# Optimization experiments

Hardware: AMD Instinct MI355X
Metric: run time of the kernel (lower is better)

Reference implementation:

```python
"""Two-layer hybrid bidirectional encoder trunk applied to two request groups that share one set of weights.

Inputs: x_prompt (BATCH, SEQ, D_MODEL), x_sample (DEC_BATCH, DEC_SEQ, D_MODEL), learned meta tokens
(N_META, D_MODEL) and per-layer weights (stacked over layers of the same kind).
Outputs: (y_prompt (BATCH, SEQ, D_MODEL), y_sample (DEC_BATCH, DEC_SEQ, D_MODEL)).
N_META learned meta tokens are prepended to every sequence and dropped from the output.
Even layers: multi-head latent attention (A) and a short gated convolution (B) as parallel head groups
sharing one input projection and one output projection.
Odd layers: grouped-query attention (C) with per-head QK RMSNorm and 2-D axial rotary positions.
Every layer: x + Mixer(RMSNorm(x)), then x + SwiGLU(RMSNorm(x)). All mixing is bidirectional.
"""
import jax
import jax.numpy as jnp
from jax import lax
import numpy as np

D_MODEL = 1024
BATCH = 8
SEQ = 4096
DEPTH = 2
DEC_BATCH = 16
DEC_SEQ = 4096

N_META = 16
GRID_W = 64
Q_BLOCK = 128
RMS_EPS = 1e-6
ROPE_THETA = 10000.0

MLA_HEADS = 4
MLA_Q_RANK = 384
MLA_KV_RANK = 256
MLA_NOPE = 128
MLA_ROPE = 64
MLA_V = 128
MLA_QK = MLA_NOPE + MLA_ROPE
CONV_DIM = D_MODEL // 2
CONV_WIDTH = 3
IN0_SPLITS = (MLA_Q_RANK, MLA_KV_RANK, MLA_ROPE, CONV_DIM, CONV_DIM, CONV_DIM)
IN0_DIM = MLA_Q_RANK + MLA_KV_RANK + MLA_ROPE + 3 * CONV_DIM
MIX0_DIM = MLA_HEADS * MLA_V + CONV_DIM

GQA_Q_HEADS = 8
GQA_KV_HEADS = 2
GQA_GROUP = GQA_Q_HEADS // GQA_KV_HEADS
GQA_HEAD_DIM = 128
AXIAL_DIM = GQA_HEAD_DIM // 2
IN1_DIM = (GQA_Q_HEADS + 2 * GQA_KV_HEADS) * GQA_HEAD_DIM
MIX1_DIM = GQA_Q_HEADS * GQA_HEAD_DIM

FFN_HIDDEN = ((8 * D_MODEL + 3 * 256 - 1) // (3 * 256)) * 256
N_EVEN = (DEPTH + 1) // 2
N_ODD = DEPTH // 2


def rms_norm(x, g):
    xf = x.astype(jnp.float32)
    y = xf * lax.rsqrt(jnp.mean(xf * xf, axis=-1, keepdims=True) + RMS_EPS)
    return (y * g.astype(jnp.float32)).astype(x.dtype)


def rope_freqs(dim):
    return ROPE_THETA ** (-jnp.arange(0, dim, 2, dtype=jnp.float32) / dim)


def rotate(x, ang):
    half = x.shape[-1] // 2
    ang = ang.reshape((ang.shape[0],) + (1,) * (x.ndim - 3) + (half,))
    cos, sin = jnp.cos(ang), jnp.sin(ang)
    xf = x.astype(jnp.float32)
    x1, x2 = xf[..., :half], xf[..., half:]
    return jnp.concatenate([x1 * cos - x2 * sin, x2 * cos + x1 * sin], axis=-1).astype(x.dtype)


def line_angles(n_total):
    pos = jnp.arange(n_total, dtype=jnp.float32)
    return pos[:, None] * rope_freqs(MLA_ROPE)[None, :]


def axial_angles(n_tok):
    rows = n_tok // GRID_W
    row_idx = jnp.repeat(jnp.arange(rows, dtype=jnp.float32), GRID_W)
    col_idx = jnp.tile(jnp.arange(GRID_W, dtype=jnp.float32), rows)
    f = rope_freqs(AXIAL_DIM)
    meta = jnp.zeros((N_META, AXIAL_DIM // 2), jnp.float32)
    ang_r = jnp.concatenate([meta, row_idx[:, None] * f[None, :]], axis=0)
    ang_c = jnp.concatenate([meta, col_idx[:, None] * f[None, :]], axis=0)
    return ang_r, ang_c


def dense_bidir_attention(q, k, v):
    scale = q.shape[-1] ** -0.5

    def attend(qb):
        s = jnp.einsum('bqhgd,bkhd->bhgqk', qb, k, preferred_element_type=jnp.float32) * scale
        p = jax.nn.softmax(s, axis=-1).astype(v.dtype)
        return jnp.einsum('bhgqk,bkhd->bqhgd', p, v)

    b, n_total = q.shape[0], q.shape[1]
    n_tok = n_total - N_META
    n_blk = n_tok // Q_BLOCK
    out_meta = attend(q[:, :N_META])
    q_blocks = jnp.moveaxis(q[:, N_META:].reshape((b, n_blk, Q_BLOCK) + q.shape[2:]), 1, 0)
    out_blocks = lax.map(attend, q_blocks)
    out_tok = jnp.moveaxis(out_blocks, 0, 1).reshape((b, n_tok) + out_blocks.shape[3:])
    return jnp.concatenate([out_meta, out_tok], axis=1)


def mla_conv_mixer(h, w_in, q_a_g, kv_a_g, w_uq, w_ukv, q_g, k_g, conv_w, w_out):
    b, n_total, _ = h.shape
    z = h @ w_in
    c_q, c_kv, k_r, g_b, g_c, u = jnp.split(z, np.cumsum(IN0_SPLITS)[:-1].tolist(), axis=-1)
    q = (rms_norm(c_q, q_a_g) @ w_uq).reshape(b, n_total, MLA_HEADS, MLA_QK)
    kv = (rms_norm(c_kv, kv_a_g) @ w_ukv).reshape(b, n_total, MLA_HEADS, MLA_NOPE + MLA_V)
    k_nope, v = kv[..., :MLA_NOPE], kv[..., MLA_NOPE:]
    k_rope = jnp.broadcast_to(k_r[:, :, None, :], (b, n_total, MLA_HEADS, MLA_ROPE))
    k = jnp.concatenate([k_nope, k_rope], axis=-1)
    q = rms_norm(q, q_g)
    k = rms_norm(k, k_g)
    ang = line_angles(n_total)
    q = jnp.concatenate([q[..., :MLA_NOPE], rotate(q[..., MLA_NOPE:], ang)], axis=-1)
    k = jnp.concatenate([k[..., :MLA_NOPE], rotate(k[..., MLA_NOPE:], ang)], axis=-1)
    attn = dense_bidir_attention(q[:, :, :, None, :], k, v).reshape(b, n_total, MLA_HEADS * MLA_V)
    cu = g_c * u
    pad = (CONV_WIDTH - 1) // 2
    cu_p = jnp.pad(cu, ((0, 0), (pad, pad), (0, 0)))
    conv = cu_p[:, 0:n_total] * conv_w[0]
    for j in range(1, CONV_WIDTH):
        conv = conv + cu_p[:, j:j + n_total] * conv_w[j]
    y_conv = g_b * conv
    return jnp.concatenate([attn, y_conv], axis=-1) @ w_out


def gqa_axial_mixer(h, w_qkv, q_g, k_g, w_out):
    b, n_total, _ = h.shape
    qd = GQA_Q_HEADS * GQA_HEAD_DIM
    kd = GQA_KV_HEADS * GQA_HEAD_DIM
    qkv = h @ w_qkv
    q = qkv[..., :qd].reshape(b, n_total, GQA_KV_HEADS, GQA_GROUP, GQA_HEAD_DIM)
    k = qkv[..., qd:qd + kd].reshape(b, n_total, GQA_KV_HEADS, GQA_HEAD_DIM)
    v = qkv[..., qd + kd:].reshape(b, n_total, GQA_KV_HEADS, GQA_HEAD_DIM)
    q = rms_norm(q, q_g)
    k = rms_norm(k, k_g)
    ang_r, ang_c = axial_angles(n_total - N_META)
    q = jnp.concatenate([rotate(q[..., :AXIAL_DIM], ang_r), rotate(q[..., AXIAL_DIM:], ang_c)], axis=-1)
    k = jnp.concatenate([rotate(k[..., :AXIAL_DIM], ang_r), rotate(k[..., AXIAL_DIM:], ang_c)], axis=-1)
    o = dense_bidir_attention(q, k, v).reshape(b, n_total, MIX1_DIM)
    return o @ w_out


def swiglu(h, w1, w3, w2):
    return (jax.nn.silu(h @ w1) * (h @ w3)) @ w2


def trunk(x, meta_tokens, mix_norm_g, ffn_norm_g, mla_w_in, mla_q_a_g, mla_kv_a_g, mla_w_uq,
          mla_w_ukv, mla_q_g, mla_k_g, conv_w, even_w_out, gqa_w_qkv, gqa_q_g, gqa_k_g,
          odd_w_out, ffn_w1, ffn_w3, ffn_w2):
    b = x.shape[0]
    meta = jnp.broadcast_to(meta_tokens.astype(x.dtype)[None], (b, N_META, D_MODEL))
    h = jnp.concatenate([meta, x], axis=1)
    for l in range(DEPTH):
        i = l // 2
        hn = rms_norm(h, mix_norm_g[l])
        if l % 2 == 0:
            h = h + mla_conv_mixer(hn, mla_w_in[i], mla_q_a_g[i], mla_kv_a_g[i], mla_w_uq[i],
                                   mla_w_ukv[i], mla_q_g[i], mla_k_g[i], conv_w[i], even_w_out[i])
        else:
            h = h + gqa_axial_mixer(hn, gqa_w_qkv[i], gqa_q_g[i], gqa_k_g[i], odd_w_out[i])
        h = h + swiglu(rms_norm(h, ffn_norm_g[l]), ffn_w1[l], ffn_w3[l], ffn_w2[l])
    return h[:, N_META:]


def setup_inputs(seed: int = 0) -> dict:
    key = jax.random.key(seed)
    ks = jax.random.split(key, 22)

    def dense(k, shape, fan_in):
        return jax.random.normal(k, shape, jnp.float32) * fan_in ** -0.5

    def gain(k, shape):
        return 1.0 + 0.02 * jax.random.normal(k, shape, jnp.float32)

    return {
        'x_prompt': jax.random.normal(ks[0], (BATCH, SEQ, D_MODEL), jnp.float32),
        'x_sample': jax.random.normal(ks[1], (DEC_BATCH, DEC_SEQ, D_MODEL), jnp.float32),
        'meta_tokens': jax.random.normal(ks[2], (N_META, D_MODEL), jnp.float32),
        'mix_norm_g': gain(ks[3], (DEPTH, D_MODEL)),
        'ffn_norm_g': gain(ks[4], (DEPTH, D_MODEL)),
        'mla_w_in': dense(ks[5], (N_EVEN, D_MODEL, IN0_DIM), D_MODEL),
        'mla_q_a_g': gain(ks[6], (N_EVEN, MLA_Q_RANK)),
        'mla_kv_a_g': gain(ks[7], (N_EVEN, MLA_KV_RANK)),
        'mla_w_uq': dense(ks[8], (N_EVEN, MLA_Q_RANK, MLA_HEADS * MLA_QK), MLA_Q_RANK),
        'mla_w_ukv': dense(ks[9], (N_EVEN, MLA_KV_RANK, MLA_HEADS * (MLA_NOPE + MLA_V)), MLA_KV_RANK),
        'mla_q_g': gain(ks[10], (N_EVEN, MLA_QK)),
        'mla_k_g': gain(ks[11], (N_EVEN, MLA_QK)),
        'conv_w': dense(ks[12], (N_EVEN, CONV_WIDTH, CONV_DIM), CONV_WIDTH),
        'even_w_out': dense(ks[13], (N_EVEN, MIX0_DIM, D_MODEL), MIX0_DIM),
        'gqa_w_qkv': dense(ks[14], (N_ODD, D_MODEL, IN1_DIM), D_MODEL),
        'gqa_q_g': gain(ks[15], (N_ODD, GQA_HEAD_DIM)),
        'gqa_k_g': gain(ks[16], (N_ODD, GQA_HEAD_DIM)),
        'odd_w_out': dense(ks[17], (N_ODD, MIX1_DIM, D_MODEL), MIX1_DIM),
        'ffn_w1': dense(ks[18], (DEPTH, D_MODEL, FFN_HIDDEN), D_MODEL),
        'ffn_w3': dense(ks[19], (DEPTH, D_MODEL, FFN_HIDDEN), D_MODEL),
        'ffn_w2': dense(ks[20], (DEPTH, FFN_HIDDEN, D_MODEL), FFN_HIDDEN),
    }


def reference(x_prompt, x_sample, meta_tokens, mix_norm_g, ffn_norm_g, mla_w_in, mla_q_a_g,
              mla_kv_a_g, mla_w_uq, mla_w_ukv, mla_q_g, mla_k_g, conv_w, even_w_out, gqa_w_qkv,
              gqa_q_g, gqa_k_g, odd_w_out, ffn_w1, ffn_w3, ffn_w2):
    y_prompt = trunk(x_prompt, meta_tokens, mix_norm_g, ffn_norm_g, mla_w_in, mla_q_a_g, mla_kv_a_g,
                     mla_w_uq, mla_w_ukv, mla_q_g, mla_k_g, conv_w, even_w_out, gqa_w_qkv, gqa_q_g,
                     gqa_k_g, odd_w_out, ffn_w1, ffn_w3, ffn_w2)
    y_sample = trunk(x_sample, meta_tokens, mix_norm_g, ffn_norm_g, mla_w_in, mla_q_a_g, mla_kv_a_g,
                     mla_w_uq, mla_w_ukv, mla_q_g, mla_k_g, conv_w, even_w_out, gqa_w_qkv, gqa_q_g,
                     gqa_k_g, odd_w_out, ffn_w1, ffn_w3, ffn_w2)
    return (y_prompt, y_sample)
```

## Files before the change

### kernel.hip

```cpp
#include <hip/hip_runtime.h>
#include <hip/hip_cooperative_groups.h>
#include <cstdio>
#include <cstring>
namespace cg = cooperative_groups;

#define DI __device__ __forceinline__
typedef unsigned short u16;
using bf16x8   = __attribute__((ext_vector_type(8))) short;
using f32x16   = __attribute__((ext_vector_type(16))) float;
using f32x4    = __attribute__((ext_vector_type(4))) float;
using f32x2    = __attribute__((ext_vector_type(2))) float;
using u32x4    = __attribute__((ext_vector_type(4))) unsigned;
using u32x2    = __attribute__((ext_vector_type(2))) unsigned;
using bf16x2_t = __attribute__((ext_vector_type(2))) __bf16;

constexpr int NTHREADS = 512;
constexpr int DM = 1024, NSEQ = 24, NMETA = 16, SEQ = 4096, L = SEQ + NMETA, LP = 4160, T = NSEQ * L;
constexpr int IN0 = 2240, FFN = 2816;
constexpr float EPS = 1e-6f;

constexpr size_t MiB = 1024 * 1024;
constexpr size_t OFF_W = 0, OFF_HM = 48 * MiB, OFF_R1 = 50 * MiB, OFF_R2 = 243 * MiB, OFF_R3 = 665 * MiB;
constexpr size_t W_IN = 0, W_UQ = W_IN + (size_t)2304 * 1024, W_UKV = W_UQ + 768 * 384, W_OUT0 = W_UKV + 1024 * 256,
                 W_QKV = W_OUT0 + 1024 * 1024, W_OUT1 = W_QKV + 1536 * 1024, W_13 = W_OUT1 + 1024 * 1024,
// ... 153 lines not shown
  PG8_WAIT_V(6); PG8_BAR;
  for (;;) {
    const bool has_next = S.next(ui + 1, nxt);
    const char* nA = has_next ? (const char*)g.A + (size_t)nxt.pm * tstep : cA; const char* nB = has_next ? (const char*)g.Bt + (size_t)nxt.pn * tstep : cB;
#pragma nounroll
    for (int t = 0; t < nt; t += 2) {
      const bool last = (t == nt - 2);
      const char* a1 = cA + (size_t)(t + 1) * kstep;
      const char* a2 = last ? nA : cA + (size_t)(t + 2) * kstep; const char* b2 = last ? nB : cB + (size_t)(t + 2) * kstep;
      const char* a3 = a2 + kstep; const char* b3 = b2 + kstep;
      PG8_LDB(B0, 0, 0); PG8_SCHED; PG8_LDA(At, 0, 0); PG8_STAGE(PG8_SA(1, 1), a1 + hstep, voffA);
      PG8_WAIT_L(8); PG8_BAR; PG8_WAIT_L(0); PG8_MMA(0, 0, At, B0); PG8_BAR; PG8_SCHED;
      PG8_LDB(B1, 0, 1); PG8_STAGE(PG8_SB(0, 0), b2, voffB);
      PG8_BAR; PG8_WAIT_L(0); PG8_MMA(0, 1, At, B1); PG8_BAR;
      PG8_LDA(At, 0, 1); PG8_STAGE(PG8_SA(0, 0), a2, voffA);
      PG8_BAR; PG8_WAIT_L(0); PG8_MMA(1, 0, At, B0); PG8_BAR; PG8_SCHED;
      PG8_STAGE(PG8_SB(0, 1), b2 + hstep, voffB);
      PG8_WAIT_V(6); PG8_BAR; PG8_MMA(1, 1, At, B1); PG8_BAR;
      PG8_LDB(B0, 1, 0); PG8_SCHED; PG8_LDA(At, 1, 0); PG8_STAGE(PG8_SA(0, 1), a2 + hstep, voffA);
      PG8_WAIT_L(8); PG8_BAR; PG8_WAIT_L(0); PG8_MMA(0, 0, At, B0); PG8_BAR; PG8_SCHED;
      PG8_LDB(B1, 1, 1); PG8_STAGE(PG8_SB(1, 0), b3, voffB);
      PG8_BAR; PG8_WAIT_L(0); PG8_MMA(0, 1, At, B1); PG8_BAR;
      PG8_LDA(At, 1, 1); PG8_STAGE(PG8_SA(1, 0), a3, voffA);
      PG8_BAR; PG8_WAIT_L(0); PG8_MMA(1, 0, At, B0); PG8_BAR; PG8_SCHED;
      PG8_STAGE(PG8_SB(1, 1), b3 + hstep, voffB);
      PG8_WAIT_V(6); PG8_BAR; PG8_MMA(1, 1, At, B1); PG8_BAR;
    }
    E(acc, cur, wr, wc, fr, fq);
    if (!has_next) break;
#pragma unroll
    for (int a = 0; a < 2; ++a)
#pragma unroll
      for (int b = 0; b < 2; ++b)
#pragma unroll
        for (int m = 0; m < 4; ++m)
#pragma unroll
          for (int n = 0; n < 2; ++n) acc[a][b][m][n] = (f32x4){0.f, 0.f, 0.f, 0.f};
    cur = nxt; cA = nA; cB = nB; ++ui;
  }
  PG8_WAIT_V(0);
  if (wr == 0) PG8_BAR;
  PG8_BAR;
#undef PG8_SA
#undef PG8_SB
#undef PG8_STAGE
#undef PG8_LDA
#undef PG8_LDB
#undef PG8_MMA
#undef PG8_WAIT_V
#undef PG8_WAIT_L
#undef PG8_BAR
#undef PG8_SCHED
}
}

constexpr int TQ = NSEQ * SEQ;
constexpr int TP = 98816;
constexpr int SMEM_BYTES = pg8::STAGE_BYTES + 16;
typedef const f32x4 (&AccRef)[2][2][4][2];
DI u32x4 pack8v(f32x4 a, f32x4 b) { return u32x4{cvtpk(a[0], a[1]), cvtpk(a[2], a[3]), cvtpk(b[0], b[1]), cvtpk(b[2], b[3])}; }

DI int vt_pos(int p) { return (p & ~12) | ((p & 4) << 1) | ((p & 8) >> 1); }
#define EPI_ROWS_BEGIN() \
  _Pragma("unroll") for (int ai = 0; ai < 2; ++ai) { if (u.pm * 256 + ai * 128 >= T) continue;
#define EPI_ROWS_END() }

struct EpiStore {
  u16* out; int ldc; int nvalid;
  DI void operator()(AccRef acc, const pg8::Unit& u, int wr, int wc, int fr, int fq) const {
    const int row0 = u.pm * 256 + wr * 64 + fr, col0 = u.pn * 256 + wc * 32 + 8 * fq;
    EPI_ROWS_BEGIN()
#pragma unroll
      for (int m = 0; m < 4; ++m) {
        u16* rp = out + (size_t)(row0 + ai * 128 + m * 16) * ldc + col0;
#pragma unroll
        for (int bj = 0; bj < 2; ++bj)
          if (col0 + bj * 128 < nvalid) *(u32x4*)(rp + bj * 128) = pack8v(acc[ai][bj][m][0], acc[ai][bj][m][1]);
      }
    EPI_ROWS_END()
  }
};
constexpr int ZLD = 1728;
struct EpiZ {
  u16* z;
  DI void operator()(AccRef acc, const pg8::Unit& u, int wr, int wc, int fr, int fq) const {
    const int row0 = u.pm * 256 + wr * 64 + fr;
    EPI_ROWS_BEGIN()
#pragma unroll
      for (int m = 0; m < 4; ++m) {
        u16* rp = z + (size_t)(row0 + ai * 128 + m * 16) * ZLD;
        if (u.pn < 5) {
          const int col0 = u.pn * 256 + wc * 32 + 8 * fq;
#pragma unroll
          for (int bj = 0; bj < 2; ++bj)
            if (col0 + bj * 128 < 1216) *(u32x4*)(rp + col0 + bj * 128) = pack8v(acc[ai][bj][m][0], acc[ai][bj][m][1]);
        } else {
          const int col0 = 1216 + (u.pn - 5) * 128 + wc * 32 + 8 * fq;
          *(u32x4*)(rp + col0) = pack8v(acc[ai][0][m][0] * acc[ai][1][m][0], acc[ai][0][m][1] * acc[ai][1][m][1]);
        }
      }
    EPI_ROWS_END()
  }
};
struct EpiKV0 {
  u16* kn; u16* vt;
  DI void operator()(AccRef acc, const pg8::Unit& u, int wr, int wc, int fr, int fq) const {
    const int row0 = u.pm * 256 + wr * 64 + fr, w0 = wc * 32 + 8 * fq, head = u.pn;
    EPI_ROWS_BEGIN()
#pragma unroll
      for (int m = 0; m < 4; ++m) {
        const int row = row0 + ai * 128 + m * 16;
        const int s = row / L, p = row - s * L;
        *(u32x4*)(kn + (size_t)row * 512 + head * 128 + w0) = pack8v(acc[ai][0][m][0], acc[ai][0][m][1]);
        u16* vp = vt + (size_t)((s * 4 + head) * 128 + w0) * LP + vt_pos(p);
#pragma unroll
        for (int n = 0; n < 2; ++n)
#pragma unroll
          for (int e = 0; e < 4; ++e) vp[(size_t)(4 * n + e) * LP] = f2bf(acc[ai][1][m][n][e]);
        asm volatile("" ::: "memory");
      }
    EPI_ROWS_END()
  }
};
struct EpiQKV1 {
  u16* qk; u16* vt; const float* ss;
  DI void operator()(AccRef acc, const pg8::Unit& u, int wr, int wc, int fr, int fq) const {
    const int row0 = u.pm * 256 + wr * 64 + fr, w0 = wc * 32 + 8 * fq;
    EPI_ROWS_BEGIN()
      float rs[4];
#pragma unroll
      for (int m = 0; m < 4; ++m) rs[m] = ss[row0 + ai * 128 + m * 16];
#pragma unroll
      for (int m = 0; m < 4; ++m) rs[m] = rsqrtf(rs[m] * (1.f / DM) + EPS);
#pragma unroll
      for (int m = 0; m < 4; ++m) {
        const int row = row0 + ai * 128 + m * 16;
        if (u.pn < 5) {
#pragma unroll
          for (int bj = 0; bj < 2; ++bj)
            *(u32x4*)(qk + (size_t)row * 1280 + u.pn * 256 + bj * 128 + w0) = pack8v(acc[ai][bj][m][0] * rs[m], acc[ai][bj][m][1] * rs[m]);
        } else {
          const int s = row / L, p = row - s * L;
#pragma unroll
          for (int bj = 0; bj < 2; ++bj) {
            u16* vp = vt + (size_t)((s * 2 + bj) * 128 + w0) * LP + vt_pos(p);
#pragma unroll
            for (int n = 0; n < 2; ++n)
#pragma unroll
              for (int e = 0; e < 4; ++e) vp[(size_t)(4 * n + e) * LP] = f2bf(acc[ai][bj][m][n][e] * rs[m]);
          }
          asm volatile("" ::: "memory");
        }
      }
    EPI_ROWS_END()
  }
};
template <int MODE>
struct EpiRes {
  Params P; const u16* hsrc; u16* hdst; float* ss;
  DI void operator()(AccRef acc, const pg8::Unit& u, int wr, int wc, int fr, int fq) const {
    const int row0 = u.pm * 256 + wr * 64 + fr, col0 = u.pn * 256 + wc * 32 + 8 * fq;
    EPI_ROWS_BEGIN()
      f32x4 r[4][2][2];
      if constexpr (MODE == 0) {
#pragma unroll
        for (int m = 0; m < 4; ++m) {
          const float* src = xrow(P, row0 + ai * 128 + m * 16) + col0;
#pragma unroll
          for (int bj = 0; bj < 2; ++bj) { r[m][bj][0] = *(const f32x4*)(src + bj * 128); r[m][bj][1] = *(const f32x4*)(src + bj * 128 + 4); }
        }
      } else {
        u32x4 rb[4][2];
#pragma unroll
        for (int m = 0; m < 4; ++m)
#pragma unroll
          for (int bj = 0; bj < 2; ++bj) {
            const int rr = row0 + ai * 128 + m * 16;
            const int sr = (MODE == 3) ? rr + NMETA * ((rr >> 12) + 1) : rr;
            rb[m][bj] = *(const u32x4*)(hsrc + (size_t)sr * DM + col0 + bj * 128);
          }
#pragma unroll
        for (int m = 0; m < 4; ++m)
#pragma unroll
          for (int bj = 0; bj < 2; ++bj) {
            r[m][bj][0] = f32x4{bf_lo(rb[m][bj][0]), bf_hi(rb[m][bj][0]), bf_lo(rb[m][bj][1]), bf_hi(rb[m][bj][1])};
            r[m][bj][1] = f32x4{bf_lo(rb[m][bj][2]), bf_hi(rb[m][bj][2]), bf_lo(rb[m][bj][3]), bf_hi(rb[m][bj][3])};
          }
      }
#pragma unroll
      for (int m = 0; m < 4; ++m) {
        const int row = row0 + ai * 128 + m * 16;
        if constexpr (MODE == 4) {
          float* dst = P.out + (size_t)row * DM + col0;
#pragma unroll
          for (int bj = 0; bj < 2; ++bj) {
            *(f32x4*)(dst + bj * 128) = r[m][bj][0] + acc[ai][bj][m][0];
            *(f32x4*)(dst + bj * 128 + 4) = r[m][bj][1] + acc[ai][bj][m][1];
          }
        } else if constexpr (MODE == 2) {
          const int s = row / L, p = row - s * L;
          if (p >= NMETA) {
            float* dst = P.out + ((size_t)s * SEQ + (p - NMETA)) * DM + col0;
#pragma unroll
            for (int bj = 0; bj < 2; ++bj) {
              *(f32x4*)(dst + bj * 128) = r[m][bj][0] + acc[ai][bj][m][0];
              *(f32x4*)(dst + bj * 128 + 4) = r[m][bj][1] + acc[ai][bj][m][1];
            }
          }
        } else {
          float s2 = 0.f;
#pragma unroll
          for (int bj = 0; bj < 2; ++bj) {
            const f32x4 r0 = r[m][bj][0] + acc[ai][bj][m][0], r1 = r[m][bj][1] + acc[ai][bj][m][1];
            *(u32x4*)(hdst + (size_t)row * DM + col0 + bj * 128) = pack8v(r0, r1);
            s2 += r0[0] * r0[0] + r0[1] * r0[1] + r0[2] * r0[2] + r0[3] * r0[3] + r1[0] * r1[0] + r1[1] * r1[1] + r1[2] * r1[2] + r1[3] * r1[3];
          }
          s2 += __shfl_xor(s2, 16);
          s2 += __shfl_xor(s2, 32);
          if (fq == 0) atomicAdd(ss + row, s2);
        }
      }
    EPI_ROWS_END()
  }
};
struct EpiSwiglu {
  u16* act; const float* ss;
  DI void operator()(AccRef acc, const pg8::Unit& u, int wr, int wc, int fr, int fq) const {
    const int row0 = u.pm * 256 + wr * 64 + fr, col0 = u.pn * 128 + wc * 32 + 8 * fq;
    EPI_ROWS_BEGIN()
      float rs[4];
#pragma unroll
      for (int m = 0; m < 4; ++m) rs[m] = ss[row0 + ai * 128 + m * 16];
#pragma unroll
      for (int m = 0; m < 4; ++m) rs[m] = rsqrtf(rs[m] * (1.f / DM) + EPS);
#pragma unroll
      for (int m = 0; m < 4; ++m) {
        const int row = row0 + ai * 128 + m * 16;
        const float ne = rs[m] * -1.4426950408889634f, r2 = rs[m] * rs[m];
        f32x4 y[2];
#pragma unroll
        for (int n = 0; n < 2; ++n)
#pragma unroll
          for (int e = 0; e < 4; ++e) {
            const float a = acc[ai][0][m][n][e], b = acc[ai][1][m][n][e];
            y[n][e] = a * b * r2 * __builtin_amdgcn_rcpf(1.f + __builtin_amdgcn_exp2f(a * ne));
          }
        *(u32x4*)(act + (size_t)row * FFN + col0) = pack8v(y[0], y[1]);
      }
    EPI_ROWS_END()
  }
};
template <class Epi>
DI void run_gemm(char* smem, const u16* A, const u16* Bt, int N, int K, const Epi& E, int shift, const int wv, const int M = TP) {
  pg8::Gemm g{A, Bt, M, N, K};
  pg8::StaticOrder S; S.init(M, N, (int)gridDim.x, (int)((obid() + shift) % gridDim.x));
  pg8::gemm_phase<Epi>((PG8_LAS unsigned char*)smem, g, S, E, wv);
}

DI void e1_phase(const Params& P, const u16* __restrict__ z, u16* __restrict__ cqn, u16* __restrict__ ckvn, u16* __restrict__ kr,
                 u16* __restrict__ mix, const int wv) {
  const int tid_ = otid(wv), wave = tid_ >> 6, lane = tid_ & 63;
  for (int t = obid() * 8 + wave; t < T; t += gridDim.x * 8) {
    const u16* zr = z + (size_t)t * ZLD;
    const int s = t / L, p = t - s * L;
    float f[8], o[8];
    {
      float ss = 0.f;
      if (lane < 48) { unpack8(*(const u32x4*)(zr + lane * 8), f);
#pragma unroll
        for (int e = 0; e < 8; ++e) ss += f[e] * f[e]; }
      ss = wave_sum(ss);
      const float r = rsqrtf(ss * (1.f / 384.f) + EPS);
      if (lane < 48) {
#pragma unroll
        for (int e = 0; e < 8; ++e) o[e] = f[e] * r * P.q_a_g[lane * 8 + e];
        *(u32x4*)(cqn + (size_t)t * 384 + lane * 8) = pack8(o);
      }
    }
    {
      float ss = 0.f;
      if (lane < 32) { unpack8(*(const u32x4*)(zr + 384 + lane * 8), f);
#pragma unroll
        for (int e = 0; e < 8; ++e) ss += f[e] * f[e]; }
      ss = wave_sum(ss);
      const float r = rsqrtf(ss * (1.f / 256.f) + EPS);
      if (lane < 32) {
#pragma unroll
        for (int e = 0; e < 8; ++e) o[e] = f[e] * r * P.kv_a_g[lane * 8 + e];
        *(u32x4*)(ckvn + (size_t)t * 256 + lane * 8) = pack8(o);
      }
    }
    if (lane < 8) *(u32x4*)(kr + (size_t)t * 64 + lane * 8) = *(const u32x4*)(zr + 640 + lane * 8);
    {
      const int c0 = lane * 8;
      float gb[8], a[8], cv[8];
      unpack8(*(const u32x4*)(zr + 704 + c0), gb);
      unpack8(*(const u32x4*)(zr + 1216 + c0), a);
#pragma unroll
      for (int e = 0; e < 8; ++e) cv[e] = P.conv_w[512 + c0 + e] * a[e];
      if (p > 0) {
        unpack8(*(const u32x4*)(zr - ZLD + 1216 + c0), a);
#pragma unroll
        for (int e = 0; e < 8; ++e) cv[e] += P.conv_w[c0 + e] * a[e];
      }
      if (p < L - 1) {
        unpack8(*(const u32x4*)(zr + ZLD + 1216 + c0), a);
#pragma unroll
        for (int e = 0; e < 8; ++e) cv[e] += P.conv_w[1024 + c0 + e] * a[e];
      }
#pragma unroll
      for (int e = 0; e < 8; ++e) o[e] = gb[e] * cv[e];
      *(u32x4*)(mix + (size_t)t * DM + 512 + c0) = pack8(o);
    }
  }
}

DI void zero_vt_pad(u16* vt, int rows, const int wv) {
  const u32x4 zz = {0u, 0u, 0u, 0u};
  for (int idx = obid() * NTHREADS + otid(wv); idx < rows * 6; idx += gridDim.x * NTHREADS) {
    const int row = idx / 6, c = idx - row * 6;
    *(u32x4*)(vt + (size_t)row * LP + L + c * 8) = zz;
  }
}

constexpr float LOG2_THETA = 13.287712379549449f;
constexpr float INV_2PI = 0.15915494309189535f;
DI void rope_sc(float pos, int j, float& sn, float& cs) {
  const float fr = exp2f(-(float)j * (LOG2_THETA / 32.f));
  float tr = pos * fr * INV_2PI;
  tr -= floorf(tr);
  sn = __builtin_amdgcn_sinf(tr);
  cs = __builtin_amdgcn_cosf(tr);
}

DI void e2_phase(const Params& P, const u16* __restrict__ qpre, const u16* __restrict__ knpre, const u16* __restrict__ kr,
                 u16* __restrict__ Qo, u16* __restrict__ Ko, const int wv) {
  const int tid_ = otid(wv), wave = tid_ >> 6, lane = tid_ & 63, hd = lane >> 4, i = lane & 15;
  for (int t = obid() * 8 + wave; t < T; t += gridDim.x * 8) {
    const int s = t / L, p = t - s * L;
    float sn[2], cs[2];
    rope_sc((float)p, 2 * i, sn[0], cs[0]); rope_sc((float)p, 2 * i + 1, sn[1], cs[1]);
#pragma unroll
    for (int which = 0; which < 2; ++which) {
      float nf[8], x1[2], x2[2];
      const float* gg = which ? P.k_g0 : P.q_g0;
      if (which == 0) {
        const u16* src = qpre + (size_t)t * 768 + hd * 192;
        unpack8(*(const u32x4*)(src + 8 * i), nf);
        const unsigned a = *(const unsigned*)(src + 128 + 2 * i), b = *(const unsigned*)(src + 160 + 2 * i);
        x1[0] = bf_lo(a); x1[1] = bf_hi(a); x2[0] = bf_lo(b); x2[1] = bf_hi(b);
      } else {
        unpack8(*(const u32x4*)(knpre + (size_t)t * 512 + hd * 128 + 8 * i), nf);
        const unsigned a = *(const unsigned*)(kr + (size_t)t * 64 + 2 * i), b = *(const unsigned*)(kr + (size_t)t * 64 + 32 + 2 * i);
        x1[0] = bf_lo(a); x1[1] = bf_hi(a); x2[0] = bf_lo(b); x2[1] = bf_hi(b);
      }
      float ss = x1[0] * x1[0] + x1[1] * x1[1] + x2[0] * x2[0] + x2[1] * x2[1];
#pragma unroll
      for (int e = 0; e < 8; ++e) ss += nf[e] * nf[e];
      ss = sum16(ss);
      const float r = rsqrtf(ss * (1.f / 192.f) + EPS);
#pragma unroll
      for (int e = 0; e < 8; ++e) nf[e] = nf[e] * r * gg[8 * i + e];
      float o1[2], o2[2];
#pragma unroll
      for (int e = 0; e < 2; ++e) {
        const float a = x1[e] * r * gg[128 + 2 * i + e], b = x2[e] * r * gg[160 + 2 * i + e];
        o1[e] = a * cs[e] - b * sn[e];
        o2[e] = b * cs[e] + a * sn[e];
      }
      if (which == 0) {
        constexpr float CQ = 0.07216878364870322f * 1.4426950408889634f;
#pragma unroll
        for (int e = 0; e < 8; ++e) nf[e] *= CQ;
        o1[0] *= CQ; o1[1] *= CQ; o2[0] *= CQ; o2[1] *= CQ;
      }
// ... 413 lines not shown
struct XcdBarrier { unsigned* bar; unsigned x; volatile LAS3 unsigned* st; };
DI XcdBarrier xcd_barrier_post(unsigned* bar, volatile LAS3 unsigned* st) {
  XcdBarrier b; b.bar = bar; b.x = xb_xcc_id(); b.st = st;
  if (threadIdx.x == 0) (void)xb_add(&bar[XB_XCNT(b.x)], 1u);
  return b;
}
DI void xcd_barrier_complete(unsigned* bar, unsigned x, unsigned& nloc, unsigned& nx) {
  const unsigned G = gridDim.x * gridDim.y * gridDim.z;
  unsigned sum, cnt, mine, sp = 0u;
  for (;;) {
    sum = 0u; cnt = 0u; mine = 0u;
#pragma unroll
    for (unsigned j = 0; j < 16; ++j) { const unsigned c = xb_ld(&bar[XB_XCNT(j)]); sum += c; cnt += (c > 0u) ? 1u : 0u; mine = (j == x) ? c : mine; }
    if (sum == G) break;
    __builtin_amdgcn_s_sleep(1);
    if ((++sp & 255u) == 0u) { if (xb_ld(&bar[XB_TMO])) break; if (sp > XB_SPIN_CAP) { atomicAdd(&bar[XB_TMO], 1u); break; } }
  }
  nloc = mine > 0u ? mine : 1u; nx = cnt > 0u ? cnt : 1u;
}
DI void xcd_barrier(unsigned* bar, const unsigned x, volatile LAS3 unsigned* st) {
  asm volatile("s_waitcnt vmcnt(0)" ::: "memory");
  __syncthreads();
  if (threadIdx.x == 0) {
    __builtin_amdgcn_s_waitcnt(0);
    unsigned nloc = st[0], nx = st[1];
    if (nloc == 0u) { xcd_barrier_complete(bar, x, nloc, nx); st[0] = nloc; st[1] = nx; }
    const unsigned old = xb_add(&bar[XB_XSUB(x)], 1u);
    const unsigned gen = old / nloc;
    if (old + 1u == (gen + 1u) * nloc) {
      __builtin_amdgcn_fence(__ATOMIC_RELEASE, "agent");
      asm volatile("s_waitcnt vmcnt(0)" ::: "memory");
      const unsigned og = xb_add(&bar[XB_TOP], 1u);
      const unsigned tg = og / nx;
      if (og + 1u == (tg + 1u) * nx) xb_add(&bar[XB_TOPGEN], 1u);
      else XB_SPIN(xb_ld(&bar[XB_TOPGEN]) == tg, bar);
      __builtin_amdgcn_fence(__ATOMIC_ACQUIRE, "agent");
      xb_add(&bar[XB_XGEN(x)], 1u);
      asm volatile("s_waitcnt vmcnt(0)" ::: "memory");
    } else {
      XB_SPIN(xb_ld(&bar[XB_XGEN(x)]) == gen, bar);
      __builtin_amdgcn_fence(__ATOMIC_ACQUIRE, "agent");
      asm volatile("s_waitcnt vmcnt(0)" ::: "memory");
    }
  }
  __syncthreads();
}
constexpr size_t O_BAR = 47 * MiB + 512 * 1024;

template <class Tp> DI Tp* uni(Tp* p) {
  const unsigned long long v = (unsigned long long)p;
  const unsigned lo = __builtin_amdgcn_readfirstlane((unsigned)v), hi = __builtin_amdgcn_readfirstlane((unsigned)(v >> 32));
  typedef __attribute__((address_space(1))) Tp* gptr_t;
  return (Tp*)(gptr_t)(((unsigned long long)hi << 32) | lo);
}
DI Params ld_params() {
  const volatile __attribute__((address_space(4))) Params* kp = (const volatile __attribute__((address_space(4))) Params*)__builtin_amdgcn_kernarg_segment_ptr();
  Params r;
#define LDF(f_) r.f_ = uni(kp->f_)
  LDF(xp); LDF(xs); LDF(meta); LDF(mix_g); LDF(ffn_g); LDF(w_in); LDF(q_a_g); LDF(kv_a_g); LDF(w_uq); LDF(w_ukv); LDF(q_g0); LDF(k_g0);
  LDF(conv_w); LDF(w_out0); LDF(w_qkv); LDF(q_g1); LDF(k_g1); LDF(w_out1); LDF(w1); LDF(w3); LDF(w2); LDF(out); LDF(ws); LDF(hmeta);
#undef LDF
  return r;
}
constexpr size_t O_W = OFF_W, O_SS = 46 * MiB, O_R1 = OFF_R1, O_R2 = OFF_R2, O_R3 = OFF_R3, O_HBA = 800 * MiB;
constexpr size_t O_Z = O_R2, O_QPRE = O_R2, O_KNPRE = O_R2 + 145 * MiB, O_CQN = O_R3, O_CKVN = O_R3 + 73 * MiB, O_VT0 = O_R3 + 122 * MiB,
                 O_KR = O_R3 + 220 * MiB, O_ACT = O_R2, O_QKPRE = O_R2, O_VT1 = O_R3, O_Q1 = O_R3 + 49 * MiB, O_K1 = O_R3 + 242 * MiB;
constexpr size_t O_K0_IN_OUT = 145 * MiB;
#define WSP(P_, off_) ((u16*)((P_).ws + (off_)))
#define WW(P_, woff_) (WSP(P_, O_W) + (woff_))

__global__ void __launch_bounds__(NTHREADS) fwd_megakernel(Params Punused) {
  extern __shared__ __attribute__((aligned(16))) char smem[];
  cg::grid_group grid = cg::this_grid();
  const int wv = __builtin_amdgcn_readfirstlane((int)(threadIdx.x >> 6));
  volatile LAS3 unsigned* xst = (volatile LAS3 unsigned*)(smem + pg8::STAGE_BYTES);
  if (threadIdx.x < 4) xst[threadIdx.x] = 0u;
  __syncthreads();
  { const Params P = ld_params(); (void)xcd_barrier_post((unsigned*)(P.ws + O_BAR), xst); }
#define GRID_BAR() do { const Params Pb_ = ld_params(); xcd_barrier((unsigned*)(Pb_.ws + O_BAR), xb_xcc_id(), xst); } while (0)
  {
    const Params P = ld_params();
    u16* W = WSP(P, O_W);
    transpose_job(P.w_in, W + W_IN, 1024, IN0, 4, nullptr, wv);
    transpose_job(P.w_uq, W + W_UQ, 384, 768, 0, nullptr, wv);
    transpose_job(P.w_ukv, W + W_UKV, 256, 1024, 0, nullptr, wv);
    transpose_job(P.w_out0, W + W_OUT0, 1024, 1024, 0, nullptr, wv);
    transpose_job(P.w_qkv, W + W_QKV, 1024, 1536, 0, P.mix_g + DM, wv);
    transpose_job(P.w_out1, W + W_OUT1, 1024, 1024, 0, nullptr, wv);
    for (int l = 0; l < 2; ++l) {
      transpose_job(P.w1 + (size_t)l * 1024 * FFN, W + W_13 + (size_t)l * 5632 * 1024, 1024, FFN, 1, P.ffn_g + l * DM, wv);
      transpose_job(P.w3 + (size_t)l * 1024 * FFN, W + W_13 + (size_t)l * 5632 * 1024, 1024, FFN, 2, P.ffn_g + l * DM, wv);
      transpose_job(P.w2 + (size_t)l * 1024 * FFN, W + W_2 + (size_t)l * 1024 * FFN, FFN, 1024, 0, nullptr, wv);
    }
    norm_phase<true>(P, P.mix_g, WSP(P, O_R1), wv);
    float* ssq = (float*)(P.ws + O_SS);
    for (int i = obid() * NTHREADS + otid(wv); i < 3 * T; i += gridDim.x * NTHREADS) ssq[i] = 0.f;
  }
  grid.sync();
  { const Params P = ld_params();
    run_gemm(smem, WSP(P, O_R1), WW(P, W_IN), 2304, 1024, EpiZ{WSP(P, O_Z)}, 0, wv); }
  GRID_BAR();
  { const Params P = ld_params();
    e1_phase(P, WSP(P, O_Z), WSP(P, O_CQN), WSP(P, O_CKVN), WSP(P, O_KR), WSP(P, O_R1), wv); }
  GRID_BAR();
  { const Params P = ld_params();
    run_gemm(smem, WSP(P, O_CQN), WW(P, W_UQ), 768, 384, EpiStore{WSP(P, O_QPRE), 768, 768}, 0, wv); }
  { const Params P = ld_params();
    run_gemm(smem, WSP(P, O_CKVN), WW(P, W_UKV), 1024, 256, EpiKV0{WSP(P, O_KNPRE), WSP(P, O_VT0)}, (int)gridDim.x - (3 * (TP / 256)) % (int)gridDim.x, wv); }
  GRID_BAR();
  { const Params P = ld_params();
    e2_phase(P, WSP(P, O_QPRE), WSP(P, O_KNPRE), WSP(P, O_KR), (u16*)P.out, (u16*)((char*)P.out + O_K0_IN_OUT), wv);
    zero_vt_pad(WSP(P, O_VT0), NSEQ * 4 * 128, wv); }
  GRID_BAR();
  { const Params P = ld_params();
    attn_phase<192, 4, 4, true>((const u16*)P.out, (const u16*)((char*)P.out + O_K0_IN_OUT), WSP(P, O_VT0), WSP(P, O_R1), P.q_g0, P.k_g0, smem, wv); }
  GRID_BAR();
  { const Params P = ld_params();
    run_gemm(smem, WSP(P, O_R1), WW(P, W_OUT0), 1024, 1024, EpiRes<0>{P, nullptr, WSP(P, O_HBA), (float*)(P.ws + O_SS)}, 0, wv); }
  GRID_BAR();
  { const Params P = ld_params();
    run_gemm(smem, WSP(P, O_HBA), WW(P, W_13), 5632, 1024, EpiSwiglu{WSP(P, O_ACT), (const float*)(P.ws + O_SS)}, 0, wv); }
  GRID_BAR();
  { const Params P = ld_params();
    run_gemm(smem, WSP(P, O_ACT), WW(P, W_2), 1024, FFN, EpiRes<1>{P, WSP(P, O_HBA), WSP(P, O_R1), (float*)(P.ws + O_SS) + T}, 0, wv); }
  GRID_BAR();
  { const Params P = ld_params();
    run_gemm(smem, WSP(P, O_R1), WW(P, W_QKV), 1536, 1024, EpiQKV1{WSP(P, O_QKPRE), WSP(P, O_VT1), (const float*)(P.ws + O_SS) + T}, 0, wv); }
  GRID_BAR();
  { const Params P = ld_params();
    e3_phase(P, WSP(P, O_QKPRE), WSP(P, O_K1), wv);
    zero_vt_pad(WSP(P, O_VT1), NSEQ * 2 * 128, wv); }
  GRID_BAR();
  { const Params P = ld_params();
    attn_phase_l1<8, 2>(WSP(P, O_QKPRE), WSP(P, O_K1), WSP(P, O_VT1), (u16*)P.out, P.q_g1, smem, wv); }
  GRID_BAR();
  { const Params P = ld_params();
    run_gemm(smem, (const u16*)P.out, WW(P, W_OUT1), 1024, 1024, EpiRes<3>{P, WSP(P, O_R1), WSP(P, O_HBA), (float*)(P.ws + O_SS) + 2 * T}, 0, wv, TQ); }
  GRID_BAR();
  { const Params P = ld_params();
    run_gemm(smem, WSP(P, O_HBA), WW(P, W_13 + (size_t)5632 * 1024), 5632, 1024, EpiSwiglu{WSP(P, O_ACT), (const float*)(P.ws + O_SS) + 2 * T}, 0, wv, TQ); }
  GRID_BAR();
  { const Params P = ld_params();
    run_gemm(smem, WSP(P, O_ACT), WW(P, W_2 + (size_t)1024 * FFN), 1024, FFN, EpiRes<4>{P, WSP(P, O_HBA), nullptr, nullptr}, 0, wv, TQ); }
}

extern "C" void kernel_launch(void* const* d_in, const int* in_sizes, int n_in, void* d_out, int out_size, void* d_ws, size_t ws_size,
                              hipStream_t stream) {
  static int grid_blocks = 0;
  if (!grid_blocks) {
    if (hipFuncSetAttribute((const void*)fwd_megakernel, hipFuncAttributeMaxDynamicSharedMemorySize, SMEM_BYTES) != hipSuccess)
      fprintf(stderr, "kernel_launch: hipFuncSetAttribute failed\n");
    int dev = 0, cus = 0, per_cu = 0;
    hipGetDevice(&dev);
    hipDeviceGetAttribute(&cus, hipDeviceAttributeMultiprocessorCount, dev);
    if (hipOccupancyMaxActiveBlocksPerMultiprocessor(&per_cu, (const void*)fwd_megakernel, NTHREADS, SMEM_BYTES) != hipSuccess || per_cu < 1) per_cu = 1;
    (void)hipGetLastError();
    grid_blocks = cus * per_cu;
  }
  Params p;
  memset(&p, 0, sizeof(p));
  p.xp = (const float*)d_in[0]; p.xs = (const float*)d_in[1]; p.meta = (const float*)d_in[2]; p.mix_g = (const float*)d_in[3];
  p.ffn_g = (const float*)d_in[4]; p.w_in = (const float*)d_in[5]; p.q_a_g = (const float*)d_in[6]; p.kv_a_g = (const float*)d_in[7];
  p.w_uq = (const float*)d_in[8]; p.w_ukv = (const float*)d_in[9]; p.q_g0 = (const float*)d_in[10]; p.k_g0 = (const float*)d_in[11];
  p.conv_w = (const float*)d_in[12]; p.w_out0 = (const float*)d_in[13]; p.w_qkv = (const float*)d_in[14]; p.q_g1 = (const float*)d_in[15];
  p.k_g1 = (const float*)d_in[16]; p.w_out1 = (const float*)d_in[17]; p.w1 = (const float*)d_in[18]; p.w3 = (const float*)d_in[19];
  p.w2 = (const float*)d_in[20];
  p.out = (float*)d_out; p.ws = (char*)d_ws; p.hmeta = (float*)((char*)d_ws + OFF_HM);
  (void)hipMemsetAsync((char*)d_ws + O_BAR, 0, XCD_BAR_WORDS * sizeof(unsigned), stream);
  void* args[] = {&p};
  hipError_t e = hipLaunchCooperativeKernel((const void*)fwd_megakernel, dim3(grid_blocks), dim3(NTHREADS), args, SMEM_BYTES, stream);
  if (e != hipSuccess) fprintf(stderr, "cooperative launch failed: %s (grid %d)\n", hipGetErrorString(e), grid_blocks);
}
```

Baseline: 8.243 ms.

## Fold MLA latent RMSNorms into input-projection and up-projection GEMM epilogues

```diff
diff --git a/kernel.hip b/kernel.hip
--- a/kernel.hip
+++ b/kernel.hip
@@ -259,18 +259,36 @@
 };
 constexpr int ZLD = 1728;
 struct EpiZ {
-  u16* z;
+  u16* z; u16* cq; u16* ckv; u16* kr; float* ssq_; float* sskv_;
   DI void operator()(AccRef acc, const pg8::Unit& u, int wr, int wc, int fr, int fq) const {
     const int row0 = u.pm * 256 + wr * 64 + fr;
     EPI_ROWS_BEGIN()
 #pragma unroll
       for (int m = 0; m < 4; ++m) {
-        u16* rp = z + (size_t)(row0 + ai * 128 + m * 16) * ZLD;
+        const int row = row0 + ai * 128 + m * 16;
+        u16* rp = z + (size_t)row * ZLD;
         if (u.pn < 5) {
           const int col0 = u.pn * 256 + wc * 32 + 8 * fq;
-#pragma unroll
-          for (int bj = 0; bj < 2; ++bj)
-            if (col0 + bj * 128 < 1216) *(u32x4*)(rp + col0 + bj * 128) = pack8v(acc[ai][bj][m][0], acc[ai][bj][m][1]);
+          float s2q = 0.f, s2kv = 0.f;
+#pragma unroll
+          for (int bj = 0; bj < 2; ++bj) {
+            const int col = col0 + bj * 128;
+            if (col < 1216) {
+              const f32x4 v0 = acc[ai][bj][m][0], v1 = acc[ai][bj][m][1];
+              const u32x4 w = pack8v(v0, v1);
+              const float s2 = v0[0] * v0[0] + v0[1] * v0[1] + v0[2] * v0[2] + v0[3] * v0[3] + v1[0] * v1[0] + v1[1] * v1[1] + v1[2] * v1[2] + v1[3] * v1[3];
+              if (col < 384)      { *(u32x4*)(cq + (size_t)row * 384 + col) = w; s2q += s2; }
+              else if (col < 640) { *(u32x4*)(ckv + (size_t)row * 256 + (col - 384)) = w; s2kv += s2; }
+              else if (col < 704) { *(u32x4*)(kr + (size_t)row * 64 + (col - 640)) = w; }
+              else                { *(u32x4*)(rp + col) = w; }
+            }
+          }
+          if (u.pn <= 2) {
+            s2q += __shfl_xor(s2q, 16); s2q += __shfl_xor(s2q, 32);
+            s2kv += __shfl_xor(s2kv, 16); s2kv += __shfl_xor(s2kv, 32);
+            if (fq == 0 && u.pn <= 1) atomicAdd(ssq_ + row, s2q);
+            if (fq == 0 && u.pn >= 1) atomicAdd(sskv_ + row, s2kv);
+          }
         } else {
           const int col0 = 1216 + (u.pn - 5) * 128 + wc * 32 + 8 * fq;
           *(u32x4*)(rp + col0) = pack8v(acc[ai][0][m][0] * acc[ai][1][m][0], acc[ai][0][m][1] * acc[ai][1][m][1]);
@@ -279,21 +297,45 @@
     EPI_ROWS_END()
   }
 };
+struct EpiStoreRS {
+  u16* out; int ldc; const float* ss; float inv_k;
+  DI void operator()(AccRef acc, const pg8::Unit& u, int wr, int wc, int fr, int fq) const {
+    const int row0 = u.pm * 256 + wr * 64 + fr, col0 = u.pn * 256 + wc * 32 + 8 * fq;
+    EPI_ROWS_BEGIN()
+      float rs[4];
+#pragma unroll
+      for (int m = 0; m < 4; ++m) rs[m] = ss[row0 + ai * 128 + m * 16];
+#pragma unroll
+      for (int m = 0; m < 4; ++m) rs[m] = rsqrtf(rs[m] * inv_k + EPS);
+#pragma unroll
+      for (int m = 0; m < 4; ++m) {
+        u16* rp = out + (size_t)(row0 + ai * 128 + m * 16) * ldc + col0;
+#pragma unroll
+        for (int bj = 0; bj < 2; ++bj) *(u32x4*)(rp + bj * 128) = pack8v(acc[ai][bj][m][0] * rs[m], acc[ai][bj][m][1] * rs[m]);
+      }
+    EPI_ROWS_END()
+  }
+};
 struct EpiKV0 {
-  u16* kn; u16* vt;
+  u16* kn; u16* vt; const float* ss;
   DI void operator()(AccRef acc, const pg8::Unit& u, int wr, int wc, int fr, int fq) const {
     const int row0 = u.pm * 256 + wr * 64 + fr, w0 = wc * 32 + 8 * fq, head = u.pn;
     EPI_ROWS_BEGIN()
+      float rs[4];
+#pragma unroll
+      for (int m = 0; m < 4; ++m) rs[m] = ss[row0 + ai * 128 + m * 16];
+#pragma unroll
+      for (int m = 0; m < 4; ++m) rs[m] = rsqrtf(rs[m] * (1.f / 256.f) + EPS);
 #pragma unroll
       for (int m = 0; m < 4; ++m) {
         const int row = row0 + ai * 128 + m * 16;
         const int s = row / L, p = row - s * L;
-        *(u32x4*)(kn + (size_t)row * 512 + head * 128 + w0) = pack8v(acc[ai][0][m][0], acc[ai][0][m][1]);
+        *(u32x4*)(kn + (size_t)row * 512 + head * 128 + w0) = pack8v(acc[ai][0][m][0] * rs[m], acc[ai][0][m][1] * rs[m]);
         u16* vp = vt + (size_t)((s * 4 + head) * 128 + w0) * LP + vt_pos(p);
 #pragma unroll
         for (int n = 0; n < 2; ++n)
 #pragma unroll
-          for (int e = 0; e < 4; ++e) vp[(size_t)(4 * n + e) * LP] = f2bf(acc[ai][1][m][n][e]);
+          for (int e = 0; e < 4; ++e) vp[(size_t)(4 * n + e) * LP] = f2bf(acc[ai][1][m][n][e] * rs[m]);
         asm volatile("" ::: "memory");
       }
     EPI_ROWS_END()
@@ -441,33 +483,6 @@
     const u16* zr = z + (size_t)t * ZLD;
     const int s = t / L, p = t - s * L;
     float f[8], o[8];
-    {
-      float ss = 0.f;
-      if (lane < 48) { unpack8(*(const u32x4*)(zr + lane * 8), f);
-#pragma unroll
-        for (int e = 0; e < 8; ++e) ss += f[e] * f[e]; }
-      ss = wave_sum(ss);
-      const float r = rsqrtf(ss * (1.f / 384.f) + EPS);
-      if (lane < 48) {
-#pragma unroll
-        for (int e = 0; e < 8; ++e) o[e] = f[e] * r * P.q_a_g[lane * 8 + e];
-        *(u32x4*)(cqn + (size_t)t * 384 + lane * 8) = pack8(o);
-      }
-    }
-    {
-      float ss = 0.f;
-      if (lane < 32) { unpack8(*(const u32x4*)(zr + 384 + lane * 8), f);
-#pragma unroll
-        for (int e = 0; e < 8; ++e) ss += f[e] * f[e]; }
-      ss = wave_sum(ss);
-      const float r = rsqrtf(ss * (1.f / 256.f) + EPS);
-      if (lane < 32) {
-#pragma unroll
-        for (int e = 0; e < 8; ++e) o[e] = f[e] * r * P.kv_a_g[lane * 8 + e];
-        *(u32x4*)(ckvn + (size_t)t * 256 + lane * 8) = pack8(o);
-      }
-    }
-    if (lane < 8) *(u32x4*)(kr + (size_t)t * 64 + lane * 8) = *(const u32x4*)(zr + 640 + lane * 8);
     {
       const int c0 = lane * 8;
       float gb[8], a[8], cv[8];
@@ -1047,8 +1062,8 @@
     const Params P = ld_params();
     u16* W = WSP(P, O_W);
     transpose_job(P.w_in, W + W_IN, 1024, IN0, 4, nullptr, wv);
-    transpose_job(P.w_uq, W + W_UQ, 384, 768, 0, nullptr, wv);
-    transpose_job(P.w_ukv, W + W_UKV, 256, 1024, 0, nullptr, wv);
+    transpose_job(P.w_uq, W + W_UQ, 384, 768, 0, P.q_a_g, wv);
+    transpose_job(P.w_ukv, W + W_UKV, 256, 1024, 0, P.kv_a_g, wv);
     transpose_job(P.w_out0, W + W_OUT0, 1024, 1024, 0, nullptr, wv);
     transpose_job(P.w_qkv, W + W_QKV, 1024, 1536, 0, P.mix_g + DM, wv);
     transpose_job(P.w_out1, W + W_OUT1, 1024, 1024, 0, nullptr, wv);
@@ -1060,18 +1075,19 @@
     norm_phase<true>(P, P.mix_g, WSP(P, O_R1), wv);
     float* ssq = (float*)(P.ws + O_SS);
     for (int i = obid() * NTHREADS + otid(wv); i < 3 * T; i += gridDim.x * NTHREADS) ssq[i] = 0.f;
+    { float* ss2 = (float*)(P.ws + OFF_HM); for (int i = obid() * NTHREADS + otid(wv); i < 2 * T; i += gridDim.x * NTHREADS) ss2[i] = 0.f; }
   }
   grid.sync();
   { const Params P = ld_params();
-    run_gemm(smem, WSP(P, O_R1), WW(P, W_IN), 2304, 1024, EpiZ{WSP(P, O_Z)}, 0, wv); }
+    run_gemm(smem, WSP(P, O_R1), WW(P, W_IN), 2304, 1024, EpiZ{WSP(P, O_Z), WSP(P, O_CQN), WSP(P, O_CKVN), WSP(P, O_KR), (float*)(P.ws + OFF_HM), (float*)(P.ws + OFF_HM) + T}, 0, wv); }
   GRID_BAR();
   { const Params P = ld_params();
     e1_phase(P, WSP(P, O_Z), WSP(P, O_CQN), WSP(P, O_CKVN), WSP(P, O_KR), WSP(P, O_R1), wv); }
   GRID_BAR();
   { const Params P = ld_params();
-    run_gemm(smem, WSP(P, O_CQN), WW(P, W_UQ), 768, 384, EpiStore{WSP(P, O_QPRE), 768, 768}, 0, wv); }
-  { const Params P = ld_params();
-    run_gemm(smem, WSP(P, O_CKVN), WW(P, W_UKV), 1024, 256, EpiKV0{WSP(P, O_KNPRE), WSP(P, O_VT0)}, (int)gridDim.x - (3 * (TP / 256)) % (int)gridDim.x, wv); }
+    run_gemm(smem, WSP(P, O_CQN), WW(P, W_UQ), 768, 384, EpiStoreRS{WSP(P, O_QPRE), 768, (const float*)(P.ws + OFF_HM), 1.f / 384.f}, 0, wv); }
+  { const Params P = ld_params();
+    run_gemm(smem, WSP(P, O_CKVN), WW(P, W_UKV), 1024, 256, EpiKV0{WSP(P, O_KNPRE), WSP(P, O_VT0), (const float*)(P.ws + OFF_HM) + T}, (int)gridDim.x - (3 * (TP / 256)) % (int)gridDim.x, wv); }
   GRID_BAR();
   { const Params P = ld_params();
     e2_phase(P, WSP(P, O_QPRE), WSP(P, O_KNPRE), WSP(P, O_KR), (u16*)P.out, (u16*)((char*)P.out + O_K0_IN_OUT), wv);
```

New measurement: 8.118 ms. Within noise of the previous version (-1.5%).
